# Performance work log

Measured on AMD Instinct MI355X. Metric: run time of the kernel, lower is better.

Reference implementation:

```python
"""Two-layer hybrid bidirectional encoder trunk applied to two request groups with shared weights.

Layer 0: windowed grouped-query attention (|t-s| <= 128) with ALiBi distance penalty and a learned
per-head sink logit, in banded 128-query blocks. Layer 1: bidirectional gated linear attention
(GLA, chunked) with low-rank data-dependent forget gates, separate gates per direction.
Each mixer branch is widened Mamba-style: the combined input projection also yields a SiLU gate
of the branch width multiplying the branch output before the output projection. Post-norm with
DeepNorm residual scaling: x <- LayerNorm(alpha * x + mixer(x)).

Inputs : x_prompt (BATCH, SEQ, D_MODEL), x_sample (DEC_BATCH, DEC_SEQ, D_MODEL), weights.
Outputs: (y_prompt (BATCH, SEQ, D_MODEL), y_sample (DEC_BATCH, DEC_SEQ, D_MODEL)).
"""
import jax, jax.numpy as jnp
from jax import lax
import numpy as np

D_MODEL = 1024
BATCH = 8
SEQ = 4096
DEPTH = 2
DEC_BATCH = 16
DEC_SEQ = 4096

A_HEADS = 16
A_KV_HEADS = 4
A_HEAD_DIM = D_MODEL // A_HEADS
A_WIDTH = A_HEADS * A_HEAD_DIM
A_KV_WIDTH = A_KV_HEADS * A_HEAD_DIM
WINDOW = 128
BLOCK = 128
A_SPLITS = (A_WIDTH, A_KV_WIDTH, A_KV_WIDTH, A_WIDTH)

G_HEADS = 4
G_KEY_WIDTH = D_MODEL // 2
G_VAL_WIDTH = D_MODEL
G_KEY_DIM = G_KEY_WIDTH // G_HEADS
G_VAL_DIM = G_VAL_WIDTH // G_HEADS
G_GATE_RANK = 16
G_GATE_TAU = 16.0
G_CHUNK = 64
G_SPLITS = (G_KEY_WIDTH, G_KEY_WIDTH, G_VAL_WIDTH, G_VAL_WIDTH, G_GATE_RANK, G_GATE_RANK)

LN_EPS = 1e-5
RMS_EPS = 1e-6
DN_ALPHA = (2 * DEPTH) ** 0.25
DN_BETA = (8 * DEPTH) ** -0.25


def _split(h, sizes):
    idx = [int(i) for i in np.cumsum(sizes)[:-1]]
    return jnp.split(h, idx, axis=-1)


def layer_norm(x, g, b):
    xf = x.astype(jnp.float32)
    mu = jnp.mean(xf, axis=-1, keepdims=True)
    var = jnp.mean(jnp.square(xf - mu), axis=-1, keepdims=True)
    y = (xf - mu) * lax.rsqrt(var + LN_EPS) * g.astype(jnp.float32) + b.astype(jnp.float32)
    return y.astype(x.dtype)


def alibi_slopes(n_heads):
    return jnp.asarray(2.0 ** (-8.0 * np.arange(1, n_heads + 1) / n_heads), dtype=jnp.float32)


def window_attention(q, k, v, sink):
    B, S, H, dh = q.shape
    KV = k.shape[2]
    rep = H // KV
    nb = S // BLOCK
    qb = (q * dh ** -0.5).reshape(B, nb, BLOCK, KV, rep, dh)
    pad = ((0, 0), (BLOCK, BLOCK), (0, 0), (0, 0))
    kp = jnp.pad(k, pad).reshape(B, nb + 2, BLOCK, KV, dh)
    vp = jnp.pad(v, pad).reshape(B, nb + 2, BLOCK, KV, dh)
    kw = jnp.concatenate([kp[:, :-2], kp[:, 1:-1], kp[:, 2:]], axis=2)
    vw = jnp.concatenate([vp[:, :-2], vp[:, 1:-1], vp[:, 2:]], axis=2)
    qi = jnp.arange(BLOCK)[:, None] + BLOCK
    kj = jnp.arange(3 * BLOCK)[None, :]
    dist = jnp.abs(qi - kj).astype(jnp.float32)
    in_win = dist <= WINDOW
    kpos = (jnp.arange(nb)[:, None] - 1) * BLOCK + jnp.arange(3 * BLOCK)[None, :]
    kvalid = (kpos >= 0) & (kpos < S)
    slopes = alibi_slopes(H).reshape(KV, rep)
    bias = -slopes[:, :, None, None] * dist
    sink_l = sink.astype(jnp.float32).reshape(KV, rep)

    def one_block(args):
        qn, kn, vn, valid = args
        s = jnp.einsum('bqgrd,bkgd->bgrqk', qn, kn).astype(jnp.float32) + bias
        s = jnp.where(in_win & valid[None, :], s, -1e30)
        sk = jnp.broadcast_to(sink_l[None, :, :, None, None], s.shape[:-1] + (1,))
        p = jax.nn.softmax(jnp.concatenate([s, sk], axis=-1), axis=-1)[..., :-1]
        return jnp.einsum('bgrqk,bkgd->bqgrd', p.astype(vn.dtype), vn)

    out = lax.map(one_block, (jnp.moveaxis(qb, 1, 0), jnp.moveaxis(kw, 1, 0),
                              jnp.moveaxis(vw, 1, 0), kvalid))
    return jnp.moveaxis(out, 0, 1).reshape(B, S, H * dh)


def gla_direction(q, k, v, log_a, inclusive):
    B, S, H, dk = q.shape
    dv = v.shape[-1]
    nc = S // G_CHUNK

    def chunks(t):
        return jnp.moveaxis(t.reshape(B, nc, G_CHUNK, H, t.shape[-1]), 1, 0)

    qc, kc, vc = chunks(q), chunks(k), chunks(v)
    cum = jnp.cumsum(chunks(log_a.astype(jnp.float32)), axis=2)
    idx = jnp.arange(G_CHUNK)
    mask = (idx[:, None] >= idx[None, :]) if inclusive else (idx[:, None] > idx[None, :])

    def step(state, xs):
        qn, kn, vn, bn = xs
        qf, kf, vf = qn.astype(jnp.float32), kn.astype(jnp.float32), vn.astype(jnp.float32)
        b_last = bn[:, -1]
        q_dec = qf * jnp.exp(bn)
        k_inv = kf * jnp.exp(-bn)
        k_tail = kf * jnp.exp(b_last[:, None] - bn)
        inter = jnp.einsum('bthk,bhkv->bthv', q_dec, state)
        att = jnp.where(mask, jnp.einsum('bthk,bshk->bhts', q_dec, k_inv), 0.0)
        intra = jnp.einsum('bhts,bshv->bthv', att, vf)
        new_state = jnp.exp(b_last)[..., None] * state + jnp.einsum('bshk,bshv->bhkv', k_tail, vf)
        return new_state, inter + intra

    state0 = jnp.zeros((B, H, dk, dv), jnp.float32)
    _, out = lax.scan(step, state0, (qc, kc, vc, cum))
    return jnp.moveaxis(out, 0, 1).reshape(B, S, H, dv)


def attn_mixer(x, w_in, sink, w_out):
    B, S, _ = x.shape
    q, k, v, gate = _split(x @ w_in, A_SPLITS)
    o = window_attention(q.reshape(B, S, A_HEADS, A_HEAD_DIM),
                         k.reshape(B, S, A_KV_HEADS, A_HEAD_DIM),
                         v.reshape(B, S, A_KV_HEADS, A_HEAD_DIM), sink)
    return (o * jax.nn.silu(gate)) @ w_out


def gla_mixer(x, w_in, w_gate_f, b_gate_f, w_gate_b, b_gate_b, head_norm, w_out):
    B, S, _ = x.shape
    q, k, v, gate, lr_f, lr_b = _split(x @ w_in, G_SPLITS)
    q = q.reshape(B, S, G_HEADS, G_KEY_DIM) * G_KEY_DIM ** -0.5
    k = k.reshape(B, S, G_HEADS, G_KEY_DIM)
    v = v.reshape(B, S, G_HEADS, G_VAL_DIM)
    log_f = (jax.nn.log_sigmoid((lr_f @ w_gate_f + b_gate_f).astype(jnp.float32)) / G_GATE_TAU
             ).reshape(B, S, G_HEADS, G_KEY_DIM)
    log_b = (jax.nn.log_sigmoid((lr_b @ w_gate_b + b_gate_b).astype(jnp.float32)) / G_GATE_TAU
             ).reshape(B, S, G_HEADS, G_KEY_DIM)
    o_f = gla_direction(q, k, v, log_f, True)
    flip = lambda t: jnp.flip(t, axis=1)
    o_b = flip(gla_direction(flip(q), flip(k), flip(v), flip(log_b), False))
    of = o_f + o_b
    of = of * lax.rsqrt(jnp.mean(jnp.square(of), axis=-1, keepdims=True) + RMS_EPS)
    o = (of.reshape(B, S, G_VAL_WIDTH) * head_norm.astype(jnp.float32)).astype(x.dtype)
    return (o * jax.nn.silu(gate)) @ w_out


def setup_inputs(seed: int = 0) -> dict:
    key = jax.random.key(seed)
    ks = jax.random.split(key, 20)
    n = lambda k, shape, scale: jax.random.normal(k, shape, jnp.float32) * scale
    D = D_MODEL
    return {
        "x_prompt": n(ks[0], (BATCH, SEQ, D), 1.0),
        "x_sample": n(ks[1], (DEC_BATCH, DEC_SEQ, D), 1.0),
        "l0_w_in": n(ks[2], (D, sum(A_SPLITS)), D ** -0.5),
        "l0_sink": n(ks[3], (A_HEADS,), 0.5),
        "l0_w_out": n(ks[4], (A_WIDTH, D), A_WIDTH ** -0.5 * DN_BETA),
        "l0_ln_g": 1.0 + n(ks[5], (D,), 0.02),
        "l0_ln_b": n(ks[6], (D,), 0.02),
        "l1_w_in": n(ks[7], (D, sum(G_SPLITS)), D ** -0.5),
        "l1_w_gate_f": n(ks[8], (G_GATE_RANK, G_KEY_WIDTH), G_GATE_RANK ** -0.5),
        "l1_b_gate_f": n(ks[9], (G_KEY_WIDTH,), 0.1),
        "l1_w_gate_b": n(ks[10], (G_GATE_RANK, G_KEY_WIDTH), G_GATE_RANK ** -0.5),
        "l1_b_gate_b": n(ks[11], (G_KEY_WIDTH,), 0.1),
        "l1_head_norm": 1.0 + n(ks[12], (G_VAL_WIDTH,), 0.02),
        "l1_w_out": n(ks[13], (G_VAL_WIDTH, D), G_VAL_WIDTH ** -0.5 * DN_BETA),
        "l1_ln_g": 1.0 + n(ks[14], (D,), 0.02),
        "l1_ln_b": n(ks[15], (D,), 0.02),
    }


def reference(x_prompt, x_sample, l0_w_in, l0_sink, l0_w_out, l0_ln_g, l0_ln_b,
              l1_w_in, l1_w_gate_f, l1_b_gate_f, l1_w_gate_b, l1_b_gate_b, l1_head_norm,
              l1_w_out, l1_ln_g, l1_ln_b):
    mixers = (attn_mixer, gla_mixer)
    layer_params = (
        ((l0_w_in, l0_sink, l0_w_out), l0_ln_g, l0_ln_b),
        ((l1_w_in, l1_w_gate_f, l1_b_gate_f, l1_w_gate_b, l1_b_gate_b, l1_head_norm, l1_w_out),
         l1_ln_g, l1_ln_b),
    )

    def trunk(x):
        for i in range(DEPTH):
            p, g, b = layer_params[i]
            x = layer_norm(DN_ALPHA * x + mixers[i % len(mixers)](x, *p), g, b)
        return x

    y_prompt = trunk(x_prompt)
    y_sample = trunk(x_sample)
    return (y_prompt, y_sample)
```

## Files before the change

kernel.hip:

```cpp
#include <hip/hip_runtime.h>
#include <hip/hip_cooperative_groups.h>
#include <cstdio>
namespace cg = cooperative_groups;

typedef unsigned short bf16_t;
typedef short bf16x8 __attribute__((ext_vector_type(8)));
typedef short s16x4 __attribute__((ext_vector_type(4)));
typedef float f32x16 __attribute__((ext_vector_type(16)));
typedef float f32x4 __attribute__((ext_vector_type(4)));
typedef float f32x2 __attribute__((ext_vector_type(2)));
typedef unsigned u32x4 __attribute__((ext_vector_type(4)));
typedef unsigned u32x2 __attribute__((ext_vector_type(2)));
typedef __bf16 bfv2 __attribute__((ext_vector_type(2)));
#define DI __device__ __forceinline__
#define MFMA32(a, b, c) __builtin_amdgcn_mfma_f32_32x32x16_bf16((a), (b), (c), 0, 0, 0)

constexpr int T_TOK = 98304, TP = 32768, SEQ = 4096, NSEQ = 24, D = 1024;
constexpr int NTHR = 512;
constexpr size_t MiB = 1048576;
constexpr size_t RB = 192 * MiB;
constexpr int LDS_BYTES = 147456;
constexpr float LOG2E = 1.4426950408889634f;
constexpr float DN_ALPHA = 1.4142135623730951f;

struct Params {
    const float *xp, *xs, *w0in, *sink, *w0out, *ln0g, *ln0b, *w1in, *wgf, *bgf, *wgb, *bgb, *hnorm, *w1out, *ln1g, *ln1b;
    float* out;
    unsigned char* ws;
};

DI unsigned pk2(float a, float b) { f32x2 v = {a, b}; bfv2 r = __builtin_convertvector(v, bfv2); return __builtin_bit_cast(unsigned, r); }
DI float bf_lo(unsigned u) { return __uint_as_float(u << 16); }
DI float bf_hi(unsigned u) { return __uint_as_float(u & 0xffff0000u); }
DI float bf2f(bf16_t v) { return __uint_as_float(((unsigned)v) << 16); }
DI bf16_t f2bf(float a) { return (bf16_t)(pk2(a, 0.f) & 0xffffu); }
DI bf16x8 pack8(const f32x16& x, int s) {
    u32x4 p = {pk2(x[8 * s], x[8 * s + 1]), pk2(x[8 * s + 2], x[8 * s + 3]), pk2(x[8 * s + 4], x[8 * s + 5]), pk2(x[8 * s + 6], x[8 * s + 7])};
    return __builtin_bit_cast(bf16x8, p);
}
DI bf16x8 cat44(s16x4 lo, s16x4 hi) { return __builtin_shufflevector(lo, hi, 0, 1, 2, 3, 4, 5, 6, 7); }
DI int opq_tid() { int t = threadIdx.x; asm volatile("" : "+v"(t)); return t; }
DI float silu(float x) { return x / (1.0f + __expf(-x)); }
DI const float* xrow(const Params& p, int t) { return t < TP ? p.xp + (size_t)t * D : p.xs + (size_t)(t - TP) * D; }

constexpr size_t WS_WT0IN = 0, WS_WT0OUT = WS_WT0IN + 2560 * 1024 * 2, WS_WT1IN = WS_WT0OUT + 1024 * 1024 * 2, WS_WT1OUT = WS_WT1IN + 3104 * 1024 * 2;
constexpr size_t WS_A0 = 16 * MiB, WS_A1 = WS_A0 + RB, WS_A2 = WS_A1 + RB, WS_A3 = WS_A2 + RB, WS_A4 = WS_A3 + RB, WS_A5 = WS_A4 + RB;
constexpr size_t WS_K0 = WS_A3, WS_V0T = WS_A3 + 48 * MiB;
constexpr size_t WS_ELF = WS_A5, WS_ELB = WS_A5 + 1536 * 512 * 4;
constexpr size_t WS_STAT0 = WS_A5 + 6 * MiB, WS_STAT1 = WS_STAT0 + 3 * MiB, WS_CNT = WS_STAT1 + 3 * MiB;

DI void phase_convert(const Params& p, unsigned char* smem) {
    bf16_t* xb = (bf16_t*)(p.ws + WS_A0);
    const int tid = opq_tid();
    const size_t n8 = (size_t)T_TOK * D / 8;
    for (size_t i = (size_t)blockIdx.x * NTHR + tid; i < n8; i += (size_t)gridDim.x * NTHR) {
        const size_t e = i * 8; const int t = (int)(e >> 10);
        const float* src = xrow(p, t) + (e & 1023);
        const f32x4 a = *(const f32x4*)src, b = *(const f32x4*)(src + 4);
        u32x4 o = {pk2(a[0], a[1]), pk2(a[2], a[3]), pk2(b[0], b[1]), pk2(b[2], b[3])};
        *(u32x4*)(xb + e) = o;
    }
    if (blockIdx.x == 0) for (int i = tid; i < 768; i += NTHR) ((unsigned*)(p.ws + WS_CNT))[i] = 0u;
    float* tile = (float*)smem;
    for (int u = blockIdx.x; u < 3856; u += gridDim.x) {
        int v = u; const float* W; bf16_t* Wt; int N;
        if (v < 1280) { W = p.w0in; Wt = (bf16_t*)(p.ws + WS_WT0IN); N = 2560; }
        else if ((v -= 1280) < 512) { W = p.w0out; Wt = (bf16_t*)(p.ws + WS_WT0OUT); N = 1024; }
        else if ((v -= 512) < 1552) { W = p.w1in; Wt = (bf16_t*)(p.ws + WS_WT1IN); N = 3104; }
        else { v -= 1552; W = p.w1out; Wt = (bf16_t*)(p.ws + WS_WT1OUT); N = 1024; }
        const int nn32 = N / 32, nt = v % nn32, kt = v / nn32;
#pragma unroll
        for (int q = 0; q < 4; ++q) { const int e = tid + NTHR * q, kk = e >> 5, nn = e & 31; tile[kk * 33 + nn] = W[(size_t)(kt * 64 + kk) * N + nt * 32 + nn]; }
        __syncthreads();
#pragma unroll
        for (int q = 0; q < 2; ++q) { const int e = tid + NTHR * q, nn = e >> 5, kp = e & 31;
            *(unsigned*)(Wt + (size_t)(nt * 32 + nn) * 1024 + kt * 64 + 2 * kp) = pk2(tile[(2 * kp) * 33 + nn], tile[(2 * kp + 1) * 33 + nn]); }
        __syncthreads();
    }
}

DI void gemm_kloop(const bf16_t* __restrict__ P, const bf16_t* __restrict__ Q, unsigned char* smem, f32x16 (&acc)[4][2], int tid) {
    const int lane = tid & 63, wid = tid >> 6, wi = wid >> 2, wj = wid & 3, r = lane & 31, h = lane >> 5;
    const int crow = tid >> 3, ccol = (tid & 7) * 8;
#pragma unroll
    for (int a = 0; a < 4; ++a)
#pragma unroll
        for (int b = 0; b < 2; ++b)
#pragma unroll
            for (int i = 0; i < 16; ++i) acc[a][b][i] = 0.f;
    u32x4 rp[4], rq[4];
    const unsigned char* Pb = (const unsigned char*)P;
    const unsigned char* Qb = (const unsigned char*)Q;
    const unsigned voff = (unsigned)(crow * 1024 + ccol) * 2u;
    unsigned char* sw = smem + (crow * 72 + ccol) * 2;
#pragma unroll
    for (int u = 0; u < 4; ++u) { rp[u] = *(const u32x4*)(Pb + (size_t)u * 131072 + voff); rq[u] = *(const u32x4*)(Qb + (size_t)u * 131072 + voff); }
#pragma unroll
    for (int u = 0; u < 4; ++u) { *(u32x4*)(sw + u * 64 * 144) = rp[u]; *(u32x4*)(sw + 36864 + u * 64 * 144) = rq[u]; }
#pragma unroll
    for (int u = 0; u < 4; ++u) { rp[u] = *(const u32x4*)(Pb + (size_t)u * 131072 + 128 + voff); rq[u] = *(const u32x4*)(Qb + (size_t)u * 131072 + 128 + voff); }
    __syncthreads();
    const unsigned char* fpb = smem + ((wi * 128 + r) * 72 + h * 8) * 2;
    const unsigned char* fqb = smem + 36864 + ((wj * 64 + r) * 72 + h * 8) * 2;
    for (int kt = 0; kt < 16; ++kt) {
        const int cur = kt & 1;
        if (kt + 1 < 16) {
            unsigned char* d = sw + (cur ^ 1) * 73728;
#pragma unroll
            for (int u = 0; u < 4; ++u) { *(u32x4*)(d + u * 64 * 144) = rp[u]; *(u32x4*)(d + 36864 + u * 64 * 144) = rq[u]; }
            if (kt + 2 < 16) {
                const unsigned char* Pk = Pb + (kt + 2) * 128;
                const unsigned char* Qk = Qb + (kt + 2) * 128;
#pragma unroll
                for (int u = 0; u < 4; ++u) { rp[u] = *(const u32x4*)(Pk + (size_t)u * 131072 + voff); rq[u] = *(const u32x4*)(Qk + (size_t)u * 131072 + voff); }
            }
        }
        __builtin_amdgcn_sched_barrier(0);
        const unsigned char* bp = fpb + cur * 73728;
        const unsigned char* bq = fqb + cur * 73728;
#pragma unroll
        for (int s = 0; s < 4; ++s) {
            bf16x8 fp[4], fq[2];
#pragma unroll
            for (int a = 0; a < 4; ++a) fp[a] = *(const bf16x8*)(bp + a * 32 * 144 + s * 32);
#pragma unroll
            for (int b = 0; b < 2; ++b) fq[b] = *(const bf16x8*)(bq + b * 32 * 144 + s * 32);
#pragma unroll
            for (int a = 0; a < 4; ++a)
#pragma unroll
                for (int b = 0; b < 2; ++b) acc[a][b] = MFMA32(fp[a], fq[b], acc[a][b]);
        }
        __syncthreads();
    }
}

template <class TF, class ST> DI void gemm_tile_bf16(const bf16_t* __restrict__ P, const bf16_t* __restrict__ Q, unsigned char* smem, TF tf, ST st) {
    const int tid = opq_tid(), lane = tid & 63, wid = tid >> 6, wi = wid >> 2, wj = wid & 3, r = lane & 31, h = lane >> 5;
    f32x16 acc[4][2];
    gemm_kloop(P, Q, smem, acc, tid);
#pragma unroll
    for (int a = 0; a < 4; ++a)
#pragma unroll
        for (int b = 0; b < 2; ++b)
#pragma unroll
            for (int g = 0; g < 4; ++g) {
                const int i0 = wi * 128 + a * 32 + 8 * g + 4 * h, j = wj * 64 + b * 32 + r;
                f32x4 v = {acc[a][b][4 * g], acc[a][b][4 * g + 1], acc[a][b][4 * g + 2], acc[a][b][4 * g + 3]};
                v = tf(v, i0, j);
                u32x2 o = {pk2(v[0], v[1]), pk2(v[2], v[3])};
                *(u32x2*)(smem + j * 528 + i0 * 2) = o;
            }
    __syncthreads();
#pragma unroll 4
    for (int q = 0; q < 16; ++q) {
        const int c = tid + NTHR * q, j = c >> 5, ch = c & 31;
        const u32x4 w = *(const u32x4*)(smem + j * 528 + ch * 16);
        st(j, ch * 8, w);
    }
    __syncthreads();
}

template <class EP> DI void gemm_tile_f32(const bf16_t* __restrict__ P, const bf16_t* __restrict__ Q, unsigned char* smem, EP ep) {
    const int tid = opq_tid(), lane = tid & 63, wid = tid >> 6, wi = wid >> 2, wj = wid & 3, r = lane & 31, h = lane >> 5;
    f32x16 acc[4][2];
    gemm_kloop(P, Q, smem, acc, tid);
#pragma unroll
    for (int pass = 0; pass < 2; ++pass) {
        if ((wj >> 1) == pass) {
#pragma unroll
            for (int a = 0; a < 4; ++a)
#pragma unroll
                for (int b = 0; b < 2; ++b)
#pragma unroll
                    for (int g = 0; g < 4; ++g) {
                        const int i0 = wi * 128 + a * 32 + 8 * g + 4 * h, jl = (wj & 1) * 64 + b * 32 + r;
                        f32x4 v = {acc[a][b][4 * g], acc[a][b][4 * g + 1], acc[a][b][4 * g + 2], acc[a][b][4 * g + 3]};
                        *(f32x4*)(smem + (jl * 260 + i0) * 4) = v;
                    }
        }
        __syncthreads();
#pragma unroll 4
        for (int q = 0; q < 16; ++q) {
            const int c = tid + NTHR * q, jl = c >> 6, ch = c & 63;
            const f32x4 v = *(const f32x4*)(smem + (jl * 260 + ch * 4) * 4);
            ep(pass * 128 + jl, ch * 4, v);
        }
        __syncthreads();
    }
}

DI bool gemm_unit(int it, int nN, int& pm, int& nt) {
    const int G = gridDim.x;
    if ((G & 7) == 0) {
        const int xcd = blockIdx.x & 7, l = blockIdx.x >> 3, per = G >> 3;
        const int u = it * per + l;
        if (u >= 48 * nN) return false;
        pm = (u / nN) * 8 + xcd; nt = u % nN; return true;
    } else {
        const int u = it * G + blockIdx.x;
        if (u >= 384 * nN) return false;
        pm = u / nN; nt = u % nN; return true;
    }
}

DI size_t qk_off(int sq, int hd, int ch) { return ((size_t)((sq * 4 + hd) * 64 + ch)) * 16384; }
DI size_t v1_off(int sq, int hd, int ch) { return ((size_t)((sq * 4 + hd) * 64 + ch)) * 16384; }
DI void st_bf4(bf16_t* dst, f32x4 v) { u32x2 o = {pk2(v[0], v[1]), pk2(v[2], v[3])}; *(u32x2*)dst = o; }

DI void phase_in0(const Params& p, unsigned char* smem) {
    const bf16_t* xb = (const bf16_t*)(p.ws + WS_A0);
    const bf16_t* wt = (const bf16_t*)(p.ws + WS_WT0IN);
    bf16_t* Q0 = (bf16_t*)(p.ws + WS_A1); bf16_t* G0 = (bf16_t*)(p.ws + WS_A2); bf16_t* K0 = (bf16_t*)(p.ws + WS_K0); bf16_t* V0t = (bf16_t*)(p.ws + WS_V0T);
    int pm, nt;
    auto ident = [](f32x4 v, int, int) { return v; };
    for (int it = 0; gemm_unit(it, 10, pm, nt); ++it) {
        const bf16_t* A = xb + (size_t)pm * 256 * 1024;
        const bf16_t* B = wt + (size_t)nt * 256 * 1024;
        const int t0 = pm * 256;
        if (nt == 5) {
            const int sq = t0 >> 12, tl = t0 & 4095;
            gemm_tile_bf16(A, B, smem, ident, [&](int j, int i, u32x4 w) { *(u32x4*)(V0t + ((size_t)(sq * 256 + j)) * 4096 + tl + i) = w; });
        } else if (nt < 4) {
            gemm_tile_bf16(B, A, smem, ident, [&](int j, int i, u32x4 w) { *(u32x4*)(Q0 + (size_t)(t0 + j) * 1024 + nt * 256 + i) = w; });
        } else if (nt == 4) {
            gemm_tile_bf16(B, A, smem, ident, [&](int j, int i, u32x4 w) { *(u32x4*)(K0 + (size_t)(t0 + j) * 256 + i) = w; });
        } else {
            gemm_tile_bf16(B, A, smem, [](f32x4 v, int, int) { return (f32x4){silu(v[0]), silu(v[1]), silu(v[2]), silu(v[3])}; },
                           [&](int j, int i, u32x4 w) { *(u32x4*)(G0 + (size_t)(t0 + j) * 1024 + (nt - 6) * 256 + i) = w; });
        }
    }
}

DI void phase_attn(const Params& p, unsigned char* smem) {
    const bf16_t* Q0 = (const bf16_t*)(p.ws + WS_A1); const bf16_t* G0 = (const bf16_t*)(p.ws + WS_A2);
    const bf16_t* K0 = (const bf16_t*)(p.ws + WS_K0); const bf16_t* V0t = (const bf16_t*)(p.ws + WS_V0T);
    bf16_t* og = (bf16_t*)(p.ws + WS_A4);
    bf16_t* sK = (bf16_t*)smem;
    bf16_t* sVt = (bf16_t*)(smem + 55296);
    const int tid = opq_tid(), lane = tid & 63, wid = tid >> 6, r = lane & 31, h = lane >> 5;
    for (int u = blockIdx.x; u < NSEQ * 32 * 4; u += gridDim.x) {
        const int g = u & 3, n = (u >> 2) & 31, sq = u >> 7;
        const int kbase = (n - 1) * 128;
        __syncthreads();
        const u32x4 zero4 = {0u, 0u, 0u, 0u};
#pragma unroll
        for (int q = 0; q < 6; ++q) {
            const int c = tid + NTHR * q, row = c >> 3, cc = c & 7, kpos = kbase + row;
            *(u32x4*)(sK + row * 72 + cc * 8) = (kpos >= 0 && kpos < SEQ) ? *(const u32x4*)(K0 + ((size_t)sq * SEQ + kpos) * 256 + g * 64 + cc * 8) : zero4;
        }
#pragma unroll
        for (int q = 0; q < 6; ++q) {
            const int c = tid + NTHR * q, row = c / 48, cc = c % 48, kpos = kbase + cc * 8;
            *(u32x4*)(sVt + row * 392 + cc * 8) = (kpos >= 0 && kpos < SEQ) ? *(const u32x4*)(V0t + ((size_t)(sq * 256 + g * 64 + row)) * 4096 + kpos) : zero4;
        }
        __syncthreads();
        const int head = wid >> 1, hq = g * 4 + head;
        const float slope2 = exp2f(-0.5f * (float)(hq + 1)) * LOG2E;
        const float sink2 = p.sink[hq] * LOG2E;
        const int tq0 = n * 128 + (wid & 1) * 64;
        bf16x8 qf[2][4];
        f32x16 o0[2], o1[2];
        float mrun[2], lsum[2];
#pragma unroll
        for (int e = 0; e < 2; ++e) {
            const size_t trow = (size_t)sq * SEQ + tq0 + 32 * e + r;
#pragma unroll
            for (int s = 0; s < 4; ++s) qf[e][s] = *(const bf16x8*)(Q0 + trow * 1024 + hq * 64 + s * 16 + h * 8);
#pragma unroll
            for (int i = 0; i < 16; ++i) { o0[e][i] = 0.f; o1[e][i] = 0.f; }
            mrun[e] = sink2; lsum[e] = (h == 0) ? 1.0f : 0.0f;
        }
        for (int m = -4; m <= 4; ++m) {
            const bool edge = (m == -4) || (m == 4);
            f32x16 st[2];
            int kl[2]; bool ok[2];
#pragma unroll
            for (int e = 0; e < 2; ++e) {
                const int kb = tq0 + 32 * e + 32 * m;
                ok[e] = (kb >= 0) && (kb < SEQ);
                kl[e] = kb - kbase;
#pragma unroll
                for (int i = 0; i < 16; ++i) st[e][i] = 0.f;
#pragma unroll
                for (int s = 0; s < 4; ++s) { const bf16x8 kf = *(const bf16x8*)(sK + (kl[e] + r) * 72 + s * 16 + h * 8); st[e] = MFMA32(kf, qf[e][s], st[e]); }
            }
            const float fd0 = (float)(r - 32 * m - 4 * h);
#pragma unroll
            for (int e = 0; e < 2; ++e) {
                float mx = -3.0e38f;
                const bool msk = edge || !ok[e];
#pragma unroll
                for (int i = 0; i < 16; ++i) {
                    const float fd = fabsf(fd0 - (float)((i & 3) + 8 * (i >> 2)));
                    float sc = st[e][i] * (0.125f * LOG2E) - slope2 * fd;
                    if (msk) sc = (ok[e] && fd <= 128.0f) ? sc : -3.0e38f;
                    st[e][i] = sc; mx = fmaxf(mx, sc);
                }
                mx = fmaxf(mx, __shfl_xor(mx, 32));
                const float mnew = fmaxf(mrun[e], mx);
                const float al = __builtin_amdgcn_exp2f(mrun[e] - mnew);
                mrun[e] = mnew;
                float ps = 0.f;
#pragma unroll
                for (int i = 0; i < 16; ++i) { const float pe = __builtin_amdgcn_exp2f(st[e][i] - mnew); st[e][i] = pe; ps += pe; }
                lsum[e] = lsum[e] * al + ps;
                if (__any(al != 1.0f)) {
#pragma unroll
                    for (int i = 0; i < 16; ++i) { o0[e][i] *= al; o1[e][i] *= al; }
                }
            }
#pragma unroll
            for (int e = 0; e < 2; ++e)
#pragma unroll
                for (int s2 = 0; s2 < 2; ++s2) {
                    const bf16x8 pf = pack8(st[e], s2);
                    const bf16_t* vb = sVt + r * 392 + kl[e] + 16 * s2 + 4 * h;
                    const bf16x8 v0 = cat44(*(const s16x4*)vb, *(const s16x4*)(vb + 8));
                    const bf16x8 v1 = cat44(*(const s16x4*)(vb + 32 * 392), *(const s16x4*)(vb + 32 * 392 + 8));
                    o0[e] = MFMA32(v0, pf, o0[e]);
                    o1[e] = MFMA32(v1, pf, o1[e]);
                }
        }
#pragma unroll
        for (int e = 0; e < 2; ++e) {
            const size_t trow = (size_t)sq * SEQ + tq0 + 32 * e + r;
            const float inv = 1.0f / (lsum[e] + __shfl_xor(lsum[e], 32));
#pragma unroll
            for (int dt = 0; dt < 2; ++dt)
#pragma unroll
                for (int gq = 0; gq < 4; ++gq) {
                    const int col = hq * 64 + dt * 32 + 8 * gq + 4 * h;
                    const u32x2 gt = *(const u32x2*)(G0 + trow * 1024 + col);
                    const f32x16& oo = dt ? o1[e] : o0[e];
                    f32x4 v = {oo[4 * gq] * inv * bf_lo(gt[0]), oo[4 * gq + 1] * inv * bf_hi(gt[0]), oo[4 * gq + 2] * inv * bf_lo(gt[1]), oo[4 * gq + 3] * inv * bf_hi(gt[1])};
                    st_bf4(og + trow * 1024 + col, v);
                }
        }
    }
}

template <bool L1> DI void phase_out_ln(const Params& p, unsigned char* smem) {
    const bf16_t* Ain = (const bf16_t*)(p.ws + (L1 ? WS_A2 : WS_A4));
    const bf16_t* wt = (const bf16_t*)(p.ws + (L1 ? WS_WT1OUT : WS_WT0OUT));
    bf16_t* x1b = (bf16_t*)(p.ws + WS_A0);
    float* stats = (float*)(p.ws + (L1 ? WS_STAT1 : WS_STAT0));
    unsigned* cnt = (unsigned*)(p.ws + WS_CNT) + (L1 ? 384 : 0);
    const float* gw = L1 ? p.ln1g : p.ln0g; const float* bw = L1 ? p.ln1b : p.ln0b;
    int pm, nt;
    for (int it = 0; gemm_unit(it, 4, pm, nt); ++it) {
        const bf16_t* A = Ain + (size_t)pm * 256 * 1024;
        const bf16_t* B = wt + (size_t)nt * 256 * 1024;
        const int t0 = pm * 256;
        const int tid = opq_tid(), lane = tid & 63, wid = tid >> 6, wi = wid >> 2, wj = wid & 3, r = lane & 31, h = lane >> 5;
        {
            f32x16 acc[4][2];
            gemm_kloop(B, A, smem, acc, tid);
#pragma unroll
            for (int a = 0; a < 4; ++a)
#pragma unroll
                for (int b = 0; b < 2; ++b)
#pragma unroll
                    for (int g = 0; g < 4; ++g) {
                        const int i0 = wi * 128 + a * 32 + 8 * g + 4 * h, j = wj * 64 + b * 32 + r;
                        u32x2 o = {pk2(acc[a][b][4 * g], acc[a][b][4 * g + 1]), pk2(acc[a][b][4 * g + 2], acc[a][b][4 * g + 3])};
                        *(u32x2*)(smem + j * 528 + i0 * 2) = o;
                    }
        }
        __builtin_amdgcn_sched_barrier(0);
        __syncthreads();
        __builtin_amdgcn_sched_barrier(0);
        const int col = nt * 256 + lane * 4;
        auto hrow = [&](int row) -> f32x4 {
            const int t = t0 + row;
            const u32x2 mv = *(const u32x2*)(smem + row * 528 + lane * 8);
            f32x4 xr;
            if (L1) { const u32x2 xv = *(const u32x2*)(x1b + (size_t)t * 1024 + col); xr = (f32x4){bf_lo(xv[0]), bf_hi(xv[0]), bf_lo(xv[1]), bf_hi(xv[1])}; }
            else xr = *(const f32x4*)(xrow(p, t) + col);
            return xr * DN_ALPHA + (f32x4){bf_lo(mv[0]), bf_hi(mv[0]), bf_lo(mv[1]), bf_hi(mv[1])};
        };
#pragma unroll 4
        for (int q = 0; q < 32; ++q) {
            const int row = wid + 8 * q, t = t0 + row;
            const f32x4 hv = hrow(row);
            float s1 = (hv[0] + hv[1]) + (hv[2] + hv[3]);
            float s2 = (hv[0] * hv[0] + hv[1] * hv[1]) + (hv[2] * hv[2] + hv[3] * hv[3]);
#pragma unroll
            for (int o = 1; o < 64; o <<= 1) { s1 += __shfl_xor(s1, o); s2 += __shfl_xor(s2, o); }
            if (lane < 2) __hip_atomic_store(stats + ((size_t)t * 4 + nt) * 2 + lane, lane ? s2 : s1, __ATOMIC_RELAXED, __HIP_MEMORY_SCOPE_AGENT);
        }
        asm volatile("s_waitcnt vmcnt(0)" ::: "memory");
        __syncthreads();
        if (tid == 0) {
            __hip_atomic_fetch_add(cnt + pm, 1u, __ATOMIC_RELEASE, __HIP_MEMORY_SCOPE_AGENT);
            int polls = 0;
            while (__hip_atomic_load(cnt + pm, __ATOMIC_RELAXED, __HIP_MEMORY_SCOPE_AGENT) < 4u && polls < (1 << 22)) { __builtin_amdgcn_s_sleep(2); ++polls; }
            __builtin_amdgcn_fence(__ATOMIC_ACQUIRE, "agent");
        }
        __syncthreads();
        const f32x4 gg = *(const f32x4*)(gw + col), bb = *(const f32x4*)(bw + col);
#pragma unroll 4
        for (int q = 0; q < 32; ++q) {
            const int row = wid + 8 * q, t = t0 + row;
            float sv = 0.f;
            if (lane < 8) sv = __hip_atomic_load(stats + (size_t)t * 8 + lane, __ATOMIC_RELAXED, __HIP_MEMORY_SCOPE_AGENT);
            sv += __shfl_xor(sv, 2); sv += __shfl_xor(sv, 4);
            const float s1 = __shfl(sv, 0), s2 = __shfl(sv, 1);
            const float mu = s1 * (1.0f / 1024.0f);
            const float rstd = rsqrtf(fmaxf(s2 * (1.0f / 1024.0f) - mu * mu, 0.f) + 1e-5f);
            const f32x4 y = (hrow(row) - mu) * rstd * gg + bb;
            if (L1) *(f32x4*)(p.out + (size_t)t * 1024 + col) = y;
            else st_bf4(x1b + (size_t)t * 1024 + col, y);
        }
        __syncthreads();
    }
}

DI void phase_in1(const Params& p, unsigned char* smem) {
    const bf16_t* x1b = (const bf16_t*)(p.ws + WS_A0);
    const bf16_t* wt = (const bf16_t*)(p.ws + WS_WT1IN);
    bf16_t* QK1 = (bf16_t*)(p.ws + WS_A1); bf16_t* V1t = (bf16_t*)(p.ws + WS_A2); bf16_t* G1 = (bf16_t*)(p.ws + WS_A3);
    int pm, nt;
    for (int it = 0; gemm_unit(it, 12, pm, nt); ++it) {
        const bf16_t* A = x1b + (size_t)pm * 256 * 1024;
        const bf16_t* B = wt + (size_t)nt * 256 * 1024;
        const int t0 = pm * 256;
        if (nt >= 4 && nt < 8) {
            const int sq = t0 >> 12, tl = t0 & 4095;
            gemm_tile_bf16(A, B, smem, [](f32x4 v, int, int) { return v; },
                           [&](int j, int i, u32x4 w) { *(u32x4*)(V1t + v1_off(sq, nt - 4, (tl + i) >> 6) + j * 64 + (i & 63)) = w; });
        } else if (nt < 4) {
            const float sc = nt < 2 ? 0.08838834764831845f : 1.0f;
            gemm_tile_bf16(B, A, smem, [&](f32x4 v, int, int) { return v * sc; },
                           [&](int j, int i, u32x4 w) { const int t = t0 + j, f = (nt & 1) * 256 + i;
                               *(u32x4*)(QK1 + qk_off(t >> 12, f >> 7, (t >> 6) & 63) + (nt >> 1) * 8192 + (t & 63) * 128 + (f & 127)) = w; });
        } else {
            gemm_tile_bf16(B, A, smem, [](f32x4 v, int, int) { return (f32x4){silu(v[0]), silu(v[1]), silu(v[2]), silu(v[3])}; },
                           [&](int j, int i, u32x4 w) { *(u32x4*)(G1 + (size_t)(t0 + j) * 1024 + (nt - 8) * 256 + i) = w; });
        }
    }
}

DI void phase_gates(const Params& p, unsigned char* smem) {
    const bf16_t* x1b = (const bf16_t*)(p.ws + WS_A0);
    const bf16_t* wlr = (const bf16_t*)(p.ws + WS_WT1IN) + (size_t)3072 * 1024;
    bf16_t* QK1 = (bf16_t*)(p.ws + WS_A1);
    bf16_t* QKf = (bf16_t*)(p.ws + WS_A4);
    float* part = (float*)smem;
    bf16_t* sIn = (bf16_t*)smem;
    bf16_t* sOut = (bf16_t*)(smem + 32768);
    float* sTot = (float*)(smem + 98304);
    float* lr = (float*)(smem + 102400);
    const int tid = opq_tid(), lane = tid & 63, wid = tid >> 6, r = lane & 31, h = lane >> 5;
    const int c = tid & 127, grp = tid >> 7;
    for (int cg = blockIdx.x; cg < T_TOK / 64; cg += gridDim.x) {
        const int tb = cg * 64, sq = cg >> 6, ch = cg & 63;
        {
            f32x16 a0, a1;
#pragma unroll
            for (int i = 0; i < 16; ++i) { a0[i] = 0.f; a1[i] = 0.f; }
#pragma unroll
            for (int s = 0; s < 8; ++s) {
                const int k = wid * 128 + s * 16 + h * 8;
                const bf16x8 bq = *(const bf16x8*)(wlr + (size_t)r * 1024 + k);
                const bf16x8 x0 = *(const bf16x8*)(x1b + (size_t)(tb + r) * 1024 + k);
                const bf16x8 x1 = *(const bf16x8*)(x1b + (size_t)(tb + 32 + r) * 1024 + k);
                a0 = MFMA32(x0, bq, a0); a1 = MFMA32(x1, bq, a1);
            }
            __syncthreads();
#pragma unroll
            for (int i = 0; i < 16; ++i) {
                const int t = (i & 3) + 8 * (i >> 2) + 4 * h;
                part[wid * 2048 + t * 32 + r] = a0[i];
                part[wid * 2048 + (t + 32) * 32 + r] = a1[i];
            }
            __syncthreads();
#pragma unroll
            for (int q = 0; q < 4; ++q) { const int e = tid + NTHR * q; float s = 0.f;
#pragma unroll
                for (int w = 0; w < 8; ++w) s += part[w * 2048 + e];
                lr[e] = s; }
            __syncthreads();
        }
#pragma unroll 1
        for (int hd = 0; hd < 4; ++hd) {
            bf16_t* gin = QK1 + qk_off(sq, hd, ch);
            bf16_t* gf = QKf + qk_off(sq, hd, ch);
#pragma unroll
            for (int q = 0; q < 4; ++q) *(u32x4*)(sIn + (tid + NTHR * q) * 8) = *(const u32x4*)(gin + (tid + NTHR * q) * 8);
            float pl[2][16];
#pragma unroll
            for (int dir = 0; dir < 2; ++dir) {
                const float* wg = (dir ? p.wgb : p.wgf) + hd * 128 + c;
                float w[16];
#pragma unroll
                for (int q = 0; q < 16; ++q) w[q] = wg[q * 512];
                const float bg = (dir ? p.bgb : p.bgf)[hd * 128 + c];
                float run = 0.f;
#pragma unroll
                for (int i = 0; i < 16; ++i) {
                    const f32x4* lp = (const f32x4*)(lr + (grp * 16 + i) * 32 + dir * 16);
                    const f32x4 l0 = lp[0], l1 = lp[1], l2 = lp[2], l3 = lp[3];
                    float z = bg;
                    z += l0[0] * w[0]; z += l0[1] * w[1]; z += l0[2] * w[2]; z += l0[3] * w[3];
                    z += l1[0] * w[4]; z += l1[1] * w[5]; z += l1[2] * w[6]; z += l1[3] * w[7];
                    z += l2[0] * w[8]; z += l2[1] * w[9]; z += l2[2] * w[10]; z += l2[3] * w[11];
                    z += l3[0] * w[12]; z += l3[1] * w[13]; z += l3[2] * w[14]; z += l3[3] * w[15];
                    run += (fminf(z, 0.f) - __logf(1.0f + __expf(-fabsf(z)))) * (1.0f / 16.0f);
                    pl[dir][i] = run;
                }
                sTot[(dir * 4 + grp) * 128 + c] = run;
            }
            __syncthreads();
#pragma unroll
            for (int dir = 0; dir < 2; ++dir) {
                const float t0 = sTot[(dir * 4 + 0) * 128 + c], t1 = sTot[(dir * 4 + 1) * 128 + c], t2 = sTot[(dir * 4 + 2) * 128 + c], t3 = sTot[(dir * 4 + 3) * 128 + c];
                const float tot = (t0 + t1) + (t2 + t3);
                const float base = (grp > 0 ? t0 : 0.f) + (grp > 1 ? t1 : 0.f) + (grp > 2 ? t2 : 0.f);
                if (grp == 0) ((float*)(p.ws + (dir ? WS_ELB : WS_ELF)))[(size_t)cg * 512 + hd * 128 + c] = __expf(tot);
#pragma unroll
                for (int i = 0; i < 16; ++i) {
                    const int t = grp * 16 + i;
                    const float qv = bf2f(sIn[t * 128 + c]), kv = bf2f(sIn[8192 + t * 128 + c]);
                    const float incl = base + pl[dir][i];
                    const float b = dir ? (tot - (base + (i ? pl[dir][i - 1] : 0.f))) : incl;
                    sOut[dir * 16384 + t * 128 + c] = f2bf(qv * __expf(b));
                    sOut[dir * 16384 + 8192 + t * 128 + c] = f2bf(kv * __expf(-b));
                }
            }
            __syncthreads();
#pragma unroll
            for (int q = 0; q < 4; ++q) {
                *(u32x4*)(gf + (tid + NTHR * q) * 8) = *(const u32x4*)(sOut + (tid + NTHR * q) * 8);
                *(u32x4*)(gin + (tid + NTHR * q) * 8) = *(const u32x4*)(sOut + 16384 + (tid + NTHR * q) * 8);
            }
        }
    }
}

#define LDS3 __attribute__((address_space(3)))
DI s16x4 tr_read(const bf16_t* p) { return __builtin_amdgcn_ds_read_tr16_b64_v4i16((LDS3 s16x4*)p); }
DI void phase_gla(const Params& p, unsigned char* smem) {
    const bf16_t* V1t = (const bf16_t*)(p.ws + WS_A2);
    bf16_t* sQD = (bf16_t*)smem;
    bf16_t* sKI = (bf16_t*)(smem + 17408);
    bf16_t* sVt = (bf16_t*)(smem + 34816);
    float* sEL = (float*)(smem + 71680);
    bf16_t* sAtt = (bf16_t*)(smem + 104448);
    const int tid = opq_tid(), lane = tid & 63, wid = tid >> 6, r = lane & 31, h = lane >> 5;
    const int dvs = wid * 32;
    const bf16_t* trb = sKI + (8 * h + ((lane & 15) >> 2)) * 136 + 16 * ((lane >> 4) & 1) + 4 * (lane & 3);
    for (int u = blockIdx.x; u < NSEQ * 8; u += gridDim.x) {
        const int dir = u & 1, hd = (u >> 1) & 3, sq = u >> 3;
        const bf16_t* QK = (const bf16_t*)(p.ws + (dir ? WS_A1 : WS_A4));
        const float* EL = (const float*)(p.ws + (dir ? WS_ELB : WS_ELF));
        bf16_t* od = (bf16_t*)p.out + (dir ? (size_t)T_TOK * 1024 : 0);
        f32x16 S[4];
#pragma unroll
        for (int d4 = 0; d4 < 4; ++d4)
#pragma unroll
            for (int i = 0; i < 16; ++i) S[d4][i] = 0.f;
        u32x4 rqd[2], rki[2], rv[4];
        auto gload = [&](int ch) {
            const bf16_t* gq = QK + qk_off(sq, hd, ch);
            const bf16_t* gv = V1t + v1_off(sq, hd, ch);
#pragma unroll
            for (int q = 0; q < 2; ++q) { rqd[q] = *(const u32x4*)(gq + (tid + NTHR * q) * 8); rki[q] = *(const u32x4*)(gq + 8192 + (tid + NTHR * q) * 8); }
#pragma unroll
            for (int q = 0; q < 4; ++q) rv[q] = *(const u32x4*)(gv + (tid + NTHR * q) * 8);
        };
        auto swrite = [&]() {
#pragma unroll
            for (int q = 0; q < 2; ++q) { const int c2 = tid + NTHR * q, row = c2 >> 4, cc = c2 & 15;
                *(u32x4*)(sQD + row * 136 + cc * 8) = rqd[q];
                *(u32x4*)(sKI + row * 136 + cc * 8) = rki[q]; }
#pragma unroll
            for (int q = 0; q < 4; ++q) { const int c2 = tid + NTHR * q, row = c2 >> 3, cc = c2 & 7; *(u32x4*)(sVt + row * 72 + cc * 8) = rv[q]; }
        };
        gload(dir ? 63 : 0);
        __syncthreads();
#pragma unroll 2
        for (int q = 0; q < 16; ++q) { const int e = tid + NTHR * q; sEL[e] = EL[((size_t)sq * 64 + (e >> 7)) * 512 + hd * 128 + (e & 127)]; }
        swrite();
        __syncthreads();
        for (int stp = 0; stp < 64; ++stp) {
            const int ch = dir ? 63 - stp : stp;
            if (stp + 1 < 64) gload(dir ? ch - 1 : ch + 1);
            __builtin_amdgcn_sched_barrier(0);
            if (wid < 4) {
                const int a = wid >> 1, b = wid & 1;
                bf16x8 kf[8], qf[8];
#pragma unroll
// ... 147 lines not shown
```

Baseline: 3.940 ms.

## Prefetch next GEMM tile operands across tiles and double-buffer LDS fragment reads

```diff
diff --git a/kernel.hip b/kernel.hip
--- a/kernel.hip
+++ b/kernel.hip
@@ -79,7 +79,8 @@
     }
 }
 
-DI void gemm_kloop(const bf16_t* __restrict__ P, const bf16_t* __restrict__ Q, unsigned char* smem, f32x16 (&acc)[4][2], int tid) {
+DI void gemm_kloop(const bf16_t* __restrict__ P, const bf16_t* __restrict__ Q, const bf16_t* __restrict__ nP, const bf16_t* __restrict__ nQ, bool first,
+                   unsigned char* smem, f32x16 (&acc)[4][2], u32x4 (&rp)[4], u32x4 (&rq)[4], int tid) {
     const int lane = tid & 63, wid = tid >> 6, wi = wid >> 2, wj = wid & 3, r = lane & 31, h = lane >> 5;
     const int crow = tid >> 3, ccol = (tid & 7) * 8;
 #pragma unroll
@@ -88,13 +89,16 @@
         for (int b = 0; b < 2; ++b)
 #pragma unroll
             for (int i = 0; i < 16; ++i) acc[a][b][i] = 0.f;
-    u32x4 rp[4], rq[4];
     const unsigned char* Pb = (const unsigned char*)P;
     const unsigned char* Qb = (const unsigned char*)Q;
+    const unsigned char* nPb = (const unsigned char*)nP;
+    const unsigned char* nQb = (const unsigned char*)nQ;
     const unsigned voff = (unsigned)(crow * 1024 + ccol) * 2u;
     unsigned char* sw = smem + (crow * 72 + ccol) * 2;
-#pragma unroll
-    for (int u = 0; u < 4; ++u) { rp[u] = *(const u32x4*)(Pb + (size_t)u * 131072 + voff); rq[u] = *(const u32x4*)(Qb + (size_t)u * 131072 + voff); }
+    if (first) {
+#pragma unroll
+        for (int u = 0; u < 4; ++u) { rp[u] = *(const u32x4*)(Pb + (size_t)u * 131072 + voff); rq[u] = *(const u32x4*)(Qb + (size_t)u * 131072 + voff); }
+    }
 #pragma unroll
     for (int u = 0; u < 4; ++u) { *(u32x4*)(sw + u * 64 * 144) = rp[u]; *(u32x4*)(sw + 36864 + u * 64 * 144) = rq[u]; }
 #pragma unroll
@@ -104,40 +108,47 @@
     const unsigned char* fqb = smem + 36864 + ((wj * 64 + r) * 72 + h * 8) * 2;
     for (int kt = 0; kt < 16; ++kt) {
         const int cur = kt & 1;
-        if (kt + 1 < 16) {
-            unsigned char* d = sw + (cur ^ 1) * 73728;
-#pragma unroll
-            for (int u = 0; u < 4; ++u) { *(u32x4*)(d + u * 64 * 144) = rp[u]; *(u32x4*)(d + 36864 + u * 64 * 144) = rq[u]; }
-            if (kt + 2 < 16) {
-                const unsigned char* Pk = Pb + (kt + 2) * 128;
-                const unsigned char* Qk = Qb + (kt + 2) * 128;
-#pragma unroll
-                for (int u = 0; u < 4; ++u) { rp[u] = *(const u32x4*)(Pk + (size_t)u * 131072 + voff); rq[u] = *(const u32x4*)(Qk + (size_t)u * 131072 + voff); }
-            }
-        }
-        __builtin_amdgcn_sched_barrier(0);
         const unsigned char* bp = fpb + cur * 73728;
         const unsigned char* bq = fqb + cur * 73728;
+        unsigned char* d = sw + (cur ^ 1) * 73728;
+        const unsigned char* Pk = (kt + 2 < 16) ? Pb + (kt + 2) * 128 : nPb;
+        const unsigned char* Qk = (kt + 2 < 16) ? Qb + (kt + 2) * 128 : nQb;
+        const bool stage = kt + 1 < 16;
+        bf16x8 fp[2][4], fq[2][2];
+#pragma unroll
+        for (int a = 0; a < 4; ++a) fp[0][a] = *(const bf16x8*)(bp + a * 32 * 144);
+#pragma unroll
+        for (int b = 0; b < 2; ++b) fq[0][b] = *(const bf16x8*)(bq + b * 32 * 144);
+        __builtin_amdgcn_sched_barrier(0);
 #pragma unroll
         for (int s = 0; s < 4; ++s) {
-            bf16x8 fp[4], fq[2];
-#pragma unroll
-            for (int a = 0; a < 4; ++a) fp[a] = *(const bf16x8*)(bp + a * 32 * 144 + s * 32);
-#pragma unroll
-            for (int b = 0; b < 2; ++b) fq[b] = *(const bf16x8*)(bq + b * 32 * 144 + s * 32);
+            if (s < 3) {
+#pragma unroll
+                for (int a = 0; a < 4; ++a) fp[(s + 1) & 1][a] = *(const bf16x8*)(bp + a * 32 * 144 + (s + 1) * 32);
+#pragma unroll
+                for (int b = 0; b < 2; ++b) fq[(s + 1) & 1][b] = *(const bf16x8*)(bq + b * 32 * 144 + (s + 1) * 32);
+            }
+            if (stage) {
+                *(u32x4*)(d + s * 64 * 144) = rp[s];
+                *(u32x4*)(d + 36864 + s * 64 * 144) = rq[s];
+                rp[s] = *(const u32x4*)(Pk + (size_t)s * 131072 + voff);
+                rq[s] = *(const u32x4*)(Qk + (size_t)s * 131072 + voff);
+            }
 #pragma unroll
             for (int a = 0; a < 4; ++a)
 #pragma unroll
-                for (int b = 0; b < 2; ++b) acc[a][b] = MFMA32(fp[a], fq[b], acc[a][b]);
-        }
-        __syncthreads();
-    }
-}
-
-template <class TF, class ST> DI void gemm_tile_bf16(const bf16_t* __restrict__ P, const bf16_t* __restrict__ Q, unsigned char* smem, TF tf, ST st) {
+                for (int b = 0; b < 2; ++b) acc[a][b] = MFMA32(fp[s & 1][a], fq[s & 1][b], acc[a][b]);
+            __builtin_amdgcn_sched_barrier(0);
+        }
+        __syncthreads();
+    }
+}
+
+template <class TF, class ST> DI void gemm_tile_bf16(const bf16_t* __restrict__ P, const bf16_t* __restrict__ Q, const bf16_t* __restrict__ nP, const bf16_t* __restrict__ nQ, bool first,
+                                                 u32x4 (&rp)[4], u32x4 (&rq)[4], unsigned char* smem, TF tf, ST st) {
     const int tid = opq_tid(), lane = tid & 63, wid = tid >> 6, wi = wid >> 2, wj = wid & 3, r = lane & 31, h = lane >> 5;
     f32x16 acc[4][2];
-    gemm_kloop(P, Q, smem, acc, tid);
+    gemm_kloop(P, Q, nP, nQ, first, smem, acc, rp, rq, tid);
 #pragma unroll
     for (int a = 0; a < 4; ++a)
 #pragma unroll
@@ -158,35 +169,6 @@
         st(j, ch * 8, w);
     }
     __syncthreads();
-}
-
-template <class EP> DI void gemm_tile_f32(const bf16_t* __restrict__ P, const bf16_t* __restrict__ Q, unsigned char* smem, EP ep) {
-    const int tid = opq_tid(), lane = tid & 63, wid = tid >> 6, wi = wid >> 2, wj = wid & 3, r = lane & 31, h = lane >> 5;
-    f32x16 acc[4][2];
-    gemm_kloop(P, Q, smem, acc, tid);
-#pragma unroll
-    for (int pass = 0; pass < 2; ++pass) {
-        if ((wj >> 1) == pass) {
-#pragma unroll
-            for (int a = 0; a < 4; ++a)
-#pragma unroll
-                for (int b = 0; b < 2; ++b)
-#pragma unroll
-                    for (int g = 0; g < 4; ++g) {
-                        const int i0 = wi * 128 + a * 32 + 8 * g + 4 * h, jl = (wj & 1) * 64 + b * 32 + r;
-                        f32x4 v = {acc[a][b][4 * g], acc[a][b][4 * g + 1], acc[a][b][4 * g + 2], acc[a][b][4 * g + 3]};
-                        *(f32x4*)(smem + (jl * 260 + i0) * 4) = v;
-                    }
-        }
-        __syncthreads();
-#pragma unroll 4
-        for (int q = 0; q < 16; ++q) {
-            const int c = tid + NTHR * q, jl = c >> 6, ch = c & 63;
-            const f32x4 v = *(const f32x4*)(smem + (jl * 260 + ch * 4) * 4);
-            ep(pass * 128 + jl, ch * 4, v);
-        }
-        __syncthreads();
-    }
 }
 
 DI bool gemm_unit(int it, int nN, int& pm, int& nt) {
@@ -211,23 +193,32 @@
     const bf16_t* xb = (const bf16_t*)(p.ws + WS_A0);
     const bf16_t* wt = (const bf16_t*)(p.ws + WS_WT0IN);
     bf16_t* Q0 = (bf16_t*)(p.ws + WS_A1); bf16_t* G0 = (bf16_t*)(p.ws + WS_A2); bf16_t* K0 = (bf16_t*)(p.ws + WS_K0); bf16_t* V0t = (bf16_t*)(p.ws + WS_V0T);
-    int pm, nt;
     auto ident = [](f32x4 v, int, int) { return v; };
-    for (int it = 0; gemm_unit(it, 10, pm, nt); ++it) {
-        const bf16_t* A = xb + (size_t)pm * 256 * 1024;
-        const bf16_t* B = wt + (size_t)nt * 256 * 1024;
-        const int t0 = pm * 256;
+    auto opnd = [&](int pm, int nt, const bf16_t*& P, const bf16_t*& Q) {
+        const bf16_t* A = xb + (size_t)pm * 256 * 1024; const bf16_t* B = wt + (size_t)nt * 256 * 1024;
+        if (nt == 5) { P = A; Q = B; } else { P = B; Q = A; }
+    };
+    u32x4 rp[4], rq[4];
+    int pm, nt, pm2, nt2;
+    bool have = gemm_unit(0, 10, pm, nt);
+    for (int it = 0; have; ++it) {
+        const bf16_t *P, *Q, *nP, *nQ;
+        opnd(pm, nt, P, Q);
+        const bool more = gemm_unit(it + 1, 10, pm2, nt2);
+        if (more) opnd(pm2, nt2, nP, nQ); else { nP = P; nQ = Q; }
+        const int t0 = pm * 256; const bool first = (it == 0);
         if (nt == 5) {
             const int sq = t0 >> 12, tl = t0 & 4095;
-            gemm_tile_bf16(A, B, smem, ident, [&](int j, int i, u32x4 w) { *(u32x4*)(V0t + ((size_t)(sq * 256 + j)) * 4096 + tl + i) = w; });
+            gemm_tile_bf16(P, Q, nP, nQ, first, rp, rq, smem, ident, [&](int j, int i, u32x4 w) { *(u32x4*)(V0t + ((size_t)(sq * 256 + j)) * 4096 + tl + i) = w; });
         } else if (nt < 4) {
-            gemm_tile_bf16(B, A, smem, ident, [&](int j, int i, u32x4 w) { *(u32x4*)(Q0 + (size_t)(t0 + j) * 1024 + nt * 256 + i) = w; });
+            gemm_tile_bf16(P, Q, nP, nQ, first, rp, rq, smem, ident, [&](int j, int i, u32x4 w) { *(u32x4*)(Q0 + (size_t)(t0 + j) * 1024 + nt * 256 + i) = w; });
         } else if (nt == 4) {
-            gemm_tile_bf16(B, A, smem, ident, [&](int j, int i, u32x4 w) { *(u32x4*)(K0 + (size_t)(t0 + j) * 256 + i) = w; });
+            gemm_tile_bf16(P, Q, nP, nQ, first, rp, rq, smem, ident, [&](int j, int i, u32x4 w) { *(u32x4*)(K0 + (size_t)(t0 + j) * 256 + i) = w; });
         } else {
-            gemm_tile_bf16(B, A, smem, [](f32x4 v, int, int) { return (f32x4){silu(v[0]), silu(v[1]), silu(v[2]), silu(v[3])}; },
+            gemm_tile_bf16(P, Q, nP, nQ, first, rp, rq, smem, [](f32x4 v, int, int) { return (f32x4){silu(v[0]), silu(v[1]), silu(v[2]), silu(v[3])}; },
                            [&](int j, int i, u32x4 w) { *(u32x4*)(G0 + (size_t)(t0 + j) * 1024 + (nt - 6) * 256 + i) = w; });
         }
+        have = more; pm = pm2; nt = nt2;
     }
 }
 
@@ -346,15 +337,20 @@
     float* stats = (float*)(p.ws + (L1 ? WS_STAT1 : WS_STAT0));
     unsigned* cnt = (unsigned*)(p.ws + WS_CNT) + (L1 ? 384 : 0);
     const float* gw = L1 ? p.ln1g : p.ln0g; const float* bw = L1 ? p.ln1b : p.ln0b;
-    int pm, nt;
-    for (int it = 0; gemm_unit(it, 4, pm, nt); ++it) {
+    u32x4 rp[4], rq[4];
+    int pm, nt, pm2, nt2;
+    bool have = gemm_unit(0, 4, pm, nt);
+    for (int it = 0; have; ++it) {
         const bf16_t* A = Ain + (size_t)pm * 256 * 1024;
         const bf16_t* B = wt + (size_t)nt * 256 * 1024;
+        const bool more = gemm_unit(it + 1, 4, pm2, nt2);
+        const bf16_t* nA = more ? Ain + (size_t)pm2 * 256 * 1024 : A;
+        const bf16_t* nB = more ? wt + (size_t)nt2 * 256 * 1024 : B;
         const int t0 = pm * 256;
         const int tid = opq_tid(), lane = tid & 63, wid = tid >> 6, wi = wid >> 2, wj = wid & 3, r = lane & 31, h = lane >> 5;
         {
             f32x16 acc[4][2];
-            gemm_kloop(B, A, smem, acc, tid);
+            gemm_kloop(B, A, nB, nA, it == 0, smem, acc, rp, rq, tid);
 #pragma unroll
             for (int a = 0; a < 4; ++a)
 #pragma unroll
@@ -412,6 +408,7 @@
             else st_bf4(x1b + (size_t)t * 1024 + col, y);
         }
         __syncthreads();
+        have = more; pm = pm2; nt = nt2;
     }
 }
 
@@ -419,24 +416,33 @@
     const bf16_t* x1b = (const bf16_t*)(p.ws + WS_A0);
     const bf16_t* wt = (const bf16_t*)(p.ws + WS_WT1IN);
     bf16_t* QK1 = (bf16_t*)(p.ws + WS_A1); bf16_t* V1t = (bf16_t*)(p.ws + WS_A2); bf16_t* G1 = (bf16_t*)(p.ws + WS_A3);
-    int pm, nt;
-    for (int it = 0; gemm_unit(it, 12, pm, nt); ++it) {
-        const bf16_t* A = x1b + (size_t)pm * 256 * 1024;
-        const bf16_t* B = wt + (size_t)nt * 256 * 1024;
-        const int t0 = pm * 256;
+    auto opnd = [&](int pm, int nt, const bf16_t*& P, const bf16_t*& Q) {
+        const bf16_t* A = x1b + (size_t)pm * 256 * 1024; const bf16_t* B = wt + (size_t)nt * 256 * 1024;
+        if (nt >= 4 && nt < 8) { P = A; Q = B; } else { P = B; Q = A; }
+    };
+    u32x4 rp[4], rq[4];
+    int pm, nt, pm2, nt2;
+    bool have = gemm_unit(0, 12, pm, nt);
+    for (int it = 0; have; ++it) {
+        const bf16_t *P, *Q, *nP, *nQ;
+        opnd(pm, nt, P, Q);
+        const bool more = gemm_unit(it + 1, 12, pm2, nt2);
+        if (more) opnd(pm2, nt2, nP, nQ); else { nP = P; nQ = Q; }
+        const int t0 = pm * 256; const bool first = (it == 0);
         if (nt >= 4 && nt < 8) {
             const int sq = t0 >> 12, tl = t0 & 4095;
-            gemm_tile_bf16(A, B, smem, [](f32x4 v, int, int) { return v; },
+            gemm_tile_bf16(P, Q, nP, nQ, first, rp, rq, smem, [](f32x4 v, int, int) { return v; },
                            [&](int j, int i, u32x4 w) { *(u32x4*)(V1t + v1_off(sq, nt - 4, (tl + i) >> 6) + j * 64 + (i & 63)) = w; });
         } else if (nt < 4) {
             const float sc = nt < 2 ? 0.08838834764831845f : 1.0f;
-            gemm_tile_bf16(B, A, smem, [&](f32x4 v, int, int) { return v * sc; },
+            gemm_tile_bf16(P, Q, nP, nQ, first, rp, rq, smem, [&](f32x4 v, int, int) { return v * sc; },
                            [&](int j, int i, u32x4 w) { const int t = t0 + j, f = (nt & 1) * 256 + i;
                                *(u32x4*)(QK1 + qk_off(t >> 12, f >> 7, (t >> 6) & 63) + (nt >> 1) * 8192 + (t & 63) * 128 + (f & 127)) = w; });
         } else {
-            gemm_tile_bf16(B, A, smem, [](f32x4 v, int, int) { return (f32x4){silu(v[0]), silu(v[1]), silu(v[2]), silu(v[3])}; },
+            gemm_tile_bf16(P, Q, nP, nQ, first, rp, rq, smem, [](f32x4 v, int, int) { return (f32x4){silu(v[0]), silu(v[1]), silu(v[2]), silu(v[3])}; },
                            [&](int j, int i, u32x4 w) { *(u32x4*)(G1 + (size_t)(t0 + j) * 1024 + (nt - 8) * 256 + i) = w; });
         }
+        have = more; pm = pm2; nt = nt2;
     }
 }
 
```

Measured after the change: 3.839 ms. 2.6% less time.
